# Kernel optimization log

Measured on AMD Instinct MI355X. Metric: run time of the kernel, lower is better.

## Reference

```python
"""Hybrid streaming-encoder trunk: 4 interleaved layers.

Even layers use an S5-style diagonal complex state-space mixer. Odd layers use a
short gated causal convolution mixer. Every layer then applies a 4-head
cross-attention into 256 memory tokens and a squared-ReLU MLP. Each sub-layer is
pre-RMSNorm with a plain residual add, and one final RMSNorm closes the stack.

Inputs:
  x   (BATCH, SEQ, D_MODEL) float32  residual stream
  mem (BATCH, 256, D_MODEL) float32  fixed memory tokens
  plus per-layer parameters, stacked along a leading layer axis.
Output:
  (BATCH, SEQ, D_MODEL)
"""
import math
import jax, jax.numpy as jnp
from jax import lax

D_MODEL = 1024
BATCH = 8
SEQ = 4096
DEPTH = 4

CHUNK = 64
N_MEM = 256
N_MIXERS = 2
SSM_GROUP = 16
SSM_GROUPS = D_MODEL // SSM_GROUP
SSM_STATE = 64
DT_MIN = 1e-3
DT_MAX = 1e-1
CONV_WIDTH = 3
XATTN_HEADS = 4
XATTN_HEAD_DIM = D_MODEL // XATTN_HEADS
MLP_HIDDEN = 4 * D_MODEL
N_SSM_LAYERS = (DEPTH + 1) // 2
N_CONV_LAYERS = DEPTH // 2
NORM_EPS = 1e-6


def _rms_norm(x, g):
    x32 = x.astype(jnp.float32)
    y = x32 * lax.rsqrt(jnp.mean(x32 * x32, axis=-1, keepdims=True) + NORM_EPS)
    return (y * g.astype(jnp.float32)).astype(x.dtype)


def _diag_combine(left, right):
    a1, b1 = left
    a2, b2 = right
    return a1 * a2, a2 * b1 + b2


def _s5_mixer(h, a_re, a_im, log_dt, b_re, b_im, c_re, c_im, d_skip, w_glu):
    """S5 MIMO diagonal ssm per 16-channel group, ZOH discretisation, then GELU + GLU.
    h: (B, S, D). a_*: (G, P). log_dt: (G,). b_*: (G, P, 16). c_*: (G, 16, P)."""
    bsz, seq, dm = h.shape
    n_chunks = seq // CHUNK
    f32 = jnp.float32
    u = h.astype(f32)
    lam = lax.complex(a_re.astype(f32), a_im.astype(f32))
    dt = jnp.exp(log_dt.astype(f32))[:, None]
    a_bar = jnp.exp(lam * dt)
    b = lax.complex(b_re.astype(f32), b_im.astype(f32))
    b_bar = ((a_bar - 1.0) / lam)[:, :, None] * b
    c = lax.complex(c_re.astype(f32), c_im.astype(f32))
    u_chunks = u.reshape(bsz, n_chunks, CHUNK, SSM_GROUPS, SSM_GROUP).transpose(1, 0, 2, 3, 4)
    a_seq = jnp.broadcast_to(a_bar, (CHUNK, bsz, SSM_GROUPS, SSM_STATE))

    def chunk_step(state, u_c):
        bu = jnp.einsum('bcgh,gph->cbgp', u_c.astype(jnp.complex64), b_bar)
        bu = bu.at[0].add(a_bar * state)
        _, states = lax.associative_scan(_diag_combine, (a_seq, bu), axis=0)
        y_c = jnp.einsum('cbgp,ghp->bcgh', states, c).real
        return states[-1], y_c

    state0 = jnp.zeros((bsz, SSM_GROUPS, SSM_STATE), jnp.complex64)
    _, ys = lax.scan(chunk_step, state0, u_chunks)
    y = ys.transpose(1, 0, 2, 3, 4).reshape(bsz, seq, dm) + d_skip.astype(f32) * u
    y = jax.nn.gelu(y).astype(h.dtype)
    val, gate = jnp.split(y @ w_glu, 2, axis=-1)
    return val * jax.nn.sigmoid(gate)


def _short_conv_mixer(h, w_in, conv_w, w_out):
    """y = W_out( B * causal_depthwise_conv3( C * V ) ), where [B | C | V] = h @ w_in."""
    dm = h.shape[-1]
    gate_b, gate_c, v = jnp.split(h @ w_in, 3, axis=-1)
    z = gate_c * v
    z = lax.conv_general_dilated(
        z, conv_w[:, None, :].astype(z.dtype), window_strides=(1,),
        padding=[(CONV_WIDTH - 1, 0)], dimension_numbers=('NWC', 'WIO', 'NWC'),
        feature_group_count=dm)
    return (gate_b * z) @ w_out


def _memory_cross_attention(h, mem_n, w_q, w_kv, w_o):
    bsz, seq, dm = h.shape
    n_mem = mem_n.shape[1]
    q = (h @ w_q).reshape(bsz, seq, XATTN_HEADS, XATTN_HEAD_DIM)
    k, v = jnp.split(mem_n @ w_kv, 2, axis=-1)
    k = k.reshape(bsz, n_mem, XATTN_HEADS, XATTN_HEAD_DIM)
    v = v.reshape(bsz, n_mem, XATTN_HEADS, XATTN_HEAD_DIM)
    s = jnp.einsum('bqhd,bkhd->bhqk', q.astype(jnp.float32), k.astype(jnp.float32)) * (XATTN_HEAD_DIM ** -0.5)
    p = jax.nn.softmax(s, axis=-1)
    o = jnp.einsum('bhqk,bkhd->bqhd', p, v.astype(jnp.float32)).reshape(bsz, seq, dm)
    return o.astype(h.dtype) @ w_o


def _sqrelu_mlp(h, w1, w2):
    a = jax.nn.relu(h @ w1)
    return (a * a) @ w2


def setup_inputs(seed: int = 0) -> dict:
    key = jax.random.key(seed)
    ks = jax.random.split(key, 24)
    f32 = jnp.float32
    D, G, P, H = D_MODEL, SSM_GROUPS, SSM_STATE, SSM_GROUP
    Ls, Lc = N_SSM_LAYERS, N_CONV_LAYERS

    def nrm(k, shape, scale):
        return jax.random.normal(k, shape, f32) * scale

    def gain(k, shape):
        return 1.0 + 0.02 * jax.random.normal(k, shape, f32)

    a_im_base = jnp.pi * jnp.arange(P, dtype=f32)
    return {
        "x": jax.random.normal(ks[0], (BATCH, SEQ, D), f32),
        "mem": jax.random.normal(ks[1], (BATCH, N_MEM, D), f32),
        "mem_norm_g": gain(ks[2], (D,)),
        "mix_norm_g": gain(ks[3], (DEPTH, D)),
        "xattn_norm_g": gain(ks[4], (DEPTH, D)),
        "mlp_norm_g": gain(ks[5], (DEPTH, D)),
        "s5_a_re": -0.5 + 0.01 * jax.random.normal(ks[6], (Ls, G, P), f32),
        "s5_a_im": a_im_base + 0.01 * jax.random.normal(ks[7], (Ls, G, P), f32),
        "s5_log_dt": jax.random.uniform(ks[8], (Ls, G), f32, math.log(DT_MIN), math.log(DT_MAX)),
        "s5_b_re": nrm(ks[9], (Ls, G, P, H), (2.0 * H) ** -0.5),
        "s5_b_im": nrm(ks[10], (Ls, G, P, H), (2.0 * H) ** -0.5),
        "s5_c_re": nrm(ks[11], (Ls, G, H, P), P ** -0.5),
        "s5_c_im": nrm(ks[12], (Ls, G, H, P), P ** -0.5),
        "s5_d": nrm(ks[13], (Ls, D), 1.0),
        "s5_w_glu": nrm(ks[14], (Ls, D, 2 * D), D ** -0.5),
        "conv_w_in": nrm(ks[15], (Lc, D, 3 * D), D ** -0.5),
        "conv_w": nrm(ks[16], (Lc, CONV_WIDTH, D), CONV_WIDTH ** -0.5),
        "conv_w_out": nrm(ks[17], (Lc, D, D), D ** -0.5),
        "xa_w_q": nrm(ks[18], (DEPTH, D, D), D ** -0.5),
        "xa_w_kv": nrm(ks[19], (DEPTH, D, 2 * D), D ** -0.5),
        "xa_w_o": nrm(ks[20], (DEPTH, D, D), D ** -0.5),
        "mlp_w1": nrm(ks[21], (DEPTH, D, MLP_HIDDEN), D ** -0.5),
        "mlp_w2": nrm(ks[22], (DEPTH, MLP_HIDDEN, D), MLP_HIDDEN ** -0.5),
        "final_norm_g": gain(ks[23], (D,)),
    }


def reference(x, mem, mem_norm_g, mix_norm_g, xattn_norm_g, mlp_norm_g,
              s5_a_re, s5_a_im, s5_log_dt, s5_b_re, s5_b_im, s5_c_re, s5_c_im,
              s5_d, s5_w_glu, conv_w_in, conv_w, conv_w_out,
              xa_w_q, xa_w_kv, xa_w_o, mlp_w1, mlp_w2, final_norm_g):
    mem_n = _rms_norm(mem, mem_norm_g)
    for i in range(DEPTH):
        h = _rms_norm(x, mix_norm_g[i])
        j = i // N_MIXERS
        if i % N_MIXERS == 0:
            x = x + _s5_mixer(h, s5_a_re[j], s5_a_im[j], s5_log_dt[j], s5_b_re[j], s5_b_im[j],
                              s5_c_re[j], s5_c_im[j], s5_d[j], s5_w_glu[j])
        else:
            x = x + _short_conv_mixer(h, conv_w_in[j], conv_w[j], conv_w_out[j])
        x = x + _memory_cross_attention(_rms_norm(x, xattn_norm_g[i]), mem_n,
                                        xa_w_q[i], xa_w_kv[i], xa_w_o[i])
        x = x + _sqrelu_mlp(_rms_norm(x, mlp_norm_g[i]), mlp_w1[i], mlp_w2[i])
    return _rms_norm(x, final_norm_g)
```

## Files before the change

kernel.hip:

```cpp
#include <hip/hip_runtime.h>
#include <hip/hip_cooperative_groups.h>
#include <cstdio>
#include <cstdint>
namespace cg = cooperative_groups;

namespace pg8 {
#define PG8_LAS __attribute__((address_space(3)))
typedef unsigned short bf16_t;
typedef short bf16x8 __attribute__((ext_vector_type(8)));
typedef float f32x4 __attribute__((ext_vector_type(4)));
typedef unsigned u32x4 __attribute__((ext_vector_type(4)));
typedef unsigned u32x2 __attribute__((ext_vector_type(2)));
constexpr int BM = 256, BK = 64, HALF = 128, HTB = HALF * BK * 2  , STAGE_BYTES = 8 * HTB, NXCD = 8, WGM = 8;

__host__ __device__ __forceinline__ int lds_byte(int r, int c) { const int st = (r >> 4) * 2 + (c >> 5), rr = r & 15, cc = c & 31, ob = rr * 64 + cc * 2; return st * 1024 + (ob ^ (((ob >> 9) & 1) << 5)); }
__host__ __device__ __forceinline__ void stage_rc(int b, int& R, int& C) { const int st = b / 1024, sb = b % 1024, swz = sb ^ (((sb >> 9) & 1) << 5); R = (st >> 1) * 16 + swz / 64; C = (st & 1) * 32 + (swz % 64) / 2; }
__host__ __device__ __forceinline__ int perm32(int rho) { const int n = rho >> 4, i = rho & 15; return 8 * (i >> 2) + 4 * n + (i & 3); }

struct Unit { int pm, pn; };

struct Order {
    int nM, nN, nwg, G, c; const char* A; const char* B; long am, an, bn, bb, bg;
    __device__ __forceinline__ bool next(int i, Unit& u) const {
        const long L = (long)i * G + c; if (L >= nwg) return false;
// ... 23 lines not shown
    bf16_t* o0; bf16_t* o1; const float* f0; const float* f1; float* f2; const bf16_t* b0;
    const unsigned long long* sin; unsigned long long* sout;
    __device__ __forceinline__ void operator()(const f32x4 (&acc)[2][2][4][2], const Unit& u, int wr, int wc, int fr, int fq) const {
        const int r0 = u.pm * 256 + wr * 64 + fr;
        const int cw = wc * 32 + 8 * fq;
        if (mode == M_STORE || mode == M_SCALE || mode == M_UP) {
#pragma unroll
            for (int ai = 0; ai < 2; ++ai)
#pragma unroll
                for (int m = 0; m < 4; ++m) { const int row = r0 + ai * 128 + m * 16; float rs = 1.0f;
                    if (mode != M_STORE) rs = __builtin_amdgcn_rsqf((float)sin[row] * (1.0f / (1024.0f * 1048576.0f)) + 1e-6f) * mul;
                    bf16_t* rowp = o0 + (size_t)row * ldc + u.pn * 256 + cw;
#pragma unroll
                    for (int bj = 0; bj < 2; ++bj) { f32x4 v0 = acc[ai][bj][m][0] * rs, v1 = acc[ai][bj][m][1] * rs;
                        if (mode == M_UP) {
#pragma unroll
                            for (int j = 0; j < 4; ++j) { const float a = fmaxf(v0[j], 0.f), b = fmaxf(v1[j], 0.f); v0[j] = a * a; v1[j] = b * b; } }
                        *(u32x4*)(rowp + bj * 128) = pack8(v0, v1); } }
        } else if (mode == M_CONVIN) {
#pragma unroll
            for (int ai = 0; ai < 2; ++ai)
#pragma unroll
                for (int m = 0; m < 4; ++m) { const int row = r0 + ai * 128 + m * 16;
                    const float rs = __builtin_amdgcn_rsqf((float)sin[row] * (1.0f / (1024.0f * 1048576.0f)) + 1e-6f);
                    if (u.pn < 4) { bf16_t* rowp = o0 + (size_t)row * 1024 + u.pn * 256 + cw;
#pragma unroll
                        for (int bj = 0; bj < 2; ++bj) *(u32x4*)(rowp + bj * 128) = pack8(acc[ai][bj][m][0] * rs, acc[ai][bj][m][1] * rs);
                    } else { bf16_t* rowp = o1 + (size_t)row * 1024 + (u.pn - 4) * 128 + cw; const float r2 = rs * rs;
                        *(u32x4*)rowp = pack8(acc[ai][0][m][0] * acc[ai][1][m][0] * r2, acc[ai][0][m][1] * acc[ai][1][m][1] * r2); } }
        } else if (mode == M_RES) {
#pragma unroll
            for (int ai = 0; ai < 2; ++ai)
#pragma unroll
                for (int m = 0; m < 4; ++m) { const int row = r0 + ai * 128 + m * 16; const size_t off = (size_t)row * 1024 + u.pn * 256 + cw; float ssq = 0.f;
#pragma unroll
                    for (int bj = 0; bj < 2; ++bj) { const f32x4 x0 = *(const f32x4*)(f0 + off + bj * 128), x1 = *(const f32x4*)(f0 + off + bj * 128 + 4);
                        const f32x4 v0 = acc[ai][bj][m][0] + x0, v1 = acc[ai][bj][m][1] + x1;
                        *(f32x4*)(f2 + off + bj * 128) = v0; *(f32x4*)(f2 + off + bj * 128 + 4) = v1;
                        ssq += (v0[0] * v0[0] + v0[1] * v0[1]) + (v0[2] * v0[2] + v0[3] * v0[3]) + (v1[0] * v1[0] + v1[1] * v1[1]) + (v1[2] * v1[2] + v1[3] * v1[3]);
                        if (o0) { const f32x4 g0 = *(const f32x4*)(f1 + u.pn * 256 + bj * 128 + cw), g1 = *(const f32x4*)(f1 + u.pn * 256 + bj * 128 + cw + 4); *(u32x4*)(o0 + off + bj * 128) = pack8(v0 * g0, v1 * g1); } }
                    if (sout) { ssq += __shfl_xor(ssq, 16); ssq += __shfl_xor(ssq, 32); if (fq == 0) atomicAdd(sout + row, (unsigned long long)(ssq * 1048576.0f + 0.5f)); } }
        } else if (mode == M_GLU) {
            f32x4 g[2];
#pragma unroll
            for (int n = 0; n < 2; ++n) g[n] = *(const f32x4*)(f1 + u.pn * 128 + cw + 4 * n);
#pragma unroll
            for (int ai = 0; ai < 2; ++ai)
#pragma unroll
                for (int m = 0; m < 4; ++m) { const int row = r0 + ai * 128 + m * 16; const size_t off = (size_t)row * 1024 + u.pn * 128 + cw;
                    f32x4 v[2]; float ssq = 0.f;
#pragma unroll
                    for (int n = 0; n < 2; ++n) { const f32x4 x = *(const f32x4*)(f0 + off + 4 * n); const f32x4 val = acc[ai][0][m][n], gate = acc[ai][1][m][n];
#pragma unroll
                        for (int j = 0; j < 4; ++j) { const float sg = __builtin_amdgcn_rcpf(1.0f + __builtin_amdgcn_exp2f(-1.4426950409f * gate[j])); v[n][j] = x[j] + val[j] * sg; ssq += v[n][j] * v[n][j]; }
                        *(f32x4*)(f2 + off + 4 * n) = v[n]; }
                    *(u32x4*)(o0 + off) = pack8(v[0] * g[0], v[1] * g[1]);
                    ssq += __shfl_xor(ssq, 16); ssq += __shfl_xor(ssq, 32); if (fq == 0) atomicAdd(sout + row, (unsigned long long)(ssq * 1048576.0f + 0.5f)); }
        } else if (mode == M_P) {
#pragma unroll
            for (int ai = 0; ai < 2; ++ai)
#pragma unroll
                for (int m = 0; m < 4; ++m) { const int row = r0 + ai * 128 + m * 16; bf16_t* rowp = o0 + (size_t)row * 1024 + u.pn * 256 + cw; float s = 0.f;
#pragma unroll
                    for (int bj = 0; bj < 2; ++bj) { f32x4 v0, v1;
#pragma unroll
                        for (int j = 0; j < 4; ++j) { v0[j] = __builtin_amdgcn_exp2f(acc[ai][bj][m][0][j]); v1[j] = __builtin_amdgcn_exp2f(acc[ai][bj][m][1][j]); s += v0[j] + v1[j]; }
                        *(u32x4*)(rowp + bj * 128) = pack8(v0, v1); }
                    s += __shfl_xor(s, 16); s += __shfl_xor(s, 32); if (fq == 0) atomicAdd(sout + (size_t)row * 4 + u.pn, (unsigned long long)(s * 65536.0f + 0.5f)); }
        } else if (mode == M_O) {
#pragma unroll
            for (int ai = 0; ai < 2; ++ai)
#pragma unroll
                for (int m = 0; m < 4; ++m) { const int row = r0 + ai * 128 + m * 16; const float inv = 65536.0f / (float)sin[(size_t)row * 4 + u.pn];
                    bf16_t* rowp = o0 + (size_t)row * 1024 + u.pn * 256 + cw;
#pragma unroll
                    for (int bj = 0; bj < 2; ++bj) *(u32x4*)(rowp + bj * 128) = pack8(acc[ai][bj][m][0] * inv, acc[ai][bj][m][1] * inv); }
        } else if (mode == M_G) {
#pragma unroll
            for (int ai = 0; ai < 2; ++ai)
#pragma unroll
                for (int m = 0; m < 4; ++m) { float* p = f2 + (size_t)(r0 + ai * 128 + m * 16) * 128 + cw;
                    *(f32x4*)p = acc[ai][0][m][0]; *(f32x4*)(p + 4) = acc[ai][0][m][1]; }
        } else {
            const int b = u.pm >> 6, g = u.pm & 63, ho0 = (fq & 1) * 8;
            const f32x4 d0 = *(const f32x4*)(f1 + g * 16 + ho0), d1 = *(const f32x4*)(f1 + g * 16 + ho0 + 4);
#pragma unroll
            for (int ai = 0; ai < 2; ++ai)
#pragma unroll
                for (int m = 0; m < 4; ++m) { const int c = ai * 128 + wr * 64 + m * 16 + fr;
// ... 132 lines not shown
constexpr int SG = 64, SP = 64, SH = 16, CL = 16, NCH = SEQ / CL;
constexpr int KX = CL * SH + 2 * SP;
constexpr float EPS = 1e-6f;
constexpr int NWAVES = 8, NTHR = 512;
constexpr int LDS_BYTES = 147456;

constexpr size_t MiB = 1u << 20;
constexpr size_t WS_SS = 0;
constexpr size_t WS_L = 4 * MiB;
constexpr size_t WS_ZERO_BYTES = 8 * MiB;
constexpr size_t WS_TAB = 8 * MiB;
constexpr size_t WS_F = 9 * MiB;
constexpr size_t WS_W2X = 14 * MiB;
constexpr size_t WS_MEMN = 26 * MiB;
constexpr size_t WS_KB = 30 * MiB;
constexpr size_t WS_VT = 46 * MiB;
constexpr size_t WS_WGLU = 62 * MiB, WS_WIN = 70 * MiB, WS_WOUT = 82 * MiB, WS_WQ = 86 * MiB, WS_WK = 94 * MiB, WS_WV = 102 * MiB, WS_WO = 110 * MiB, WS_W1 = 118 * MiB, WS_W2 = 150 * MiB;
constexpr size_t WS_XG = 182 * MiB;
constexpr size_t WS_BIG = 246 * MiB;
constexpr size_t WS_BAR = 502 * MiB;
constexpr size_t WS_END = 503 * MiB;
constexpr size_t BG_H = 0, BG_Q = 0, BG_P = 64 * MiB, BG_BC = 0, BG_Z = 64 * MiB, BG_UC = 128 * MiB, BG_UEXT = 0, BG_G = 96 * MiB, BG_Y = 160 * MiB;

struct Args { const float* in[24]; float* out; unsigned char* ws; };

__device__ __forceinline__ float wave_sum(float v) {
#pragma unroll
    for (int o = 1; o < 64; o <<= 1) v += __shfl_xor(v, o);
    return v;
}
__device__ __forceinline__ unsigned f2bf(float f) { unsigned u = __float_as_uint(f); return (u + 0x7fffu + ((u >> 16) & 1u)) >> 16; }
__device__ __forceinline__ unsigned pk2(float lo, float hi) { return f2bf(lo) | (f2bf(hi) << 16); }

__device__ __forceinline__ void transpose_item(const float* W, int K, int N, bf16_t* drow0, int k0, int n0, LAS float* scr, int lane) {
#pragma unroll 8
    for (int i = 0; i < 32; ++i) { const int kk = 2 * i + (lane >> 5); scr[kk * 33 + (lane & 31)] = W[(size_t)(k0 + kk) * N + n0 + (lane & 31)]; }
    asm volatile("s_waitcnt lgkmcnt(0)" ::: "memory");
    const int c = lane & 7;
#pragma unroll
    for (int j = 0; j < 4; ++j) { const int n = (lane >> 3) + 8 * j; const LAS float* s = scr + (8 * c) * 33 + n;
        u32x4 o; o.x = pk2(s[0 * 33], s[1 * 33]); o.y = pk2(s[2 * 33], s[3 * 33]); o.z = pk2(s[4 * 33], s[5 * 33]); o.w = pk2(s[6 * 33], s[7 * 33]);
        *(u32x4*)(drow0 + (size_t)n * K + k0 + 8 * c) = o; }
    asm volatile("s_waitcnt lgkmcnt(0)" ::: "memory");
}

__device__ __forceinline__ void rms_row(const float* xrow, const float* gain, int lane, f32x4 (&v)[4]) {
    const f32x4* xr = (const f32x4*)xrow + lane; const f32x4* gr = (const f32x4*)gain + lane; float s = 0.f;
#pragma unroll
    for (int j = 0; j < 4; ++j) { v[j] = xr[64 * j]; s += (v[j][0] * v[j][0] + v[j][1] * v[j][1]) + (v[j][2] * v[j][2] + v[j][3] * v[j][3]); }
    const float rstd = 1.0f / sqrtf(wave_sum(s) * (1.0f / D) + EPS);
#pragma unroll
    for (int j = 0; j < 4; ++j) v[j] = v[j] * rstd * gr[64 * j];
}

__device__ __forceinline__ void norm_chunk_to_uext(const float* x, const float* gain, bf16_t* uext, int ci, LAS unsigned char* lds, int wave, int lane) {
    const int b = ci >> 8, c = ci & 255; const size_t t0 = (size_t)b * SEQ + c * CL;
    constexpr int PITCH = 2064;
#pragma unroll
    for (int r = 0; r < 2; ++r) { const int tok = r * 8 + wave; f32x4 v[4]; rms_row(x + (t0 + tok) * D, gain, lane, v);
#pragma unroll
        for (int j = 0; j < 4; ++j) { u32x2 w; w.x = pk2(v[j][0], v[j][1]); w.y = pk2(v[j][2], v[j][3]); *(LAS u32x2*)(lds + tok * PITCH + (4 * lane + 256 * j) * 2) = w; } }
    __syncthreads();
    const int l32 = lane & 31, tk = l32 >> 1, half = l32 & 1;
#pragma unroll
    for (int gi = 0; gi < 8; gi += 2) { const int g = wave * 8 + gi + (lane >> 5);
        const u32x4 w = *(const LAS u32x4*)(lds + tk * PITCH + (g * 16 + half * 8) * 2);
        *(u32x4*)(uext + ((size_t)(b * 64 + g) * 256 + c) * KX + tk * 16 + half * 8) = w; }
    __syncthreads();
}

struct SsmIn { const float *a_re, *a_im, *log_dt, *b_re, *b_im, *c_re, *c_im; unsigned char* ws; };
__device__ __forceinline__ void build_ssm(const SsmIn& a, int j, int g, LAS unsigned char* lds, int tid) {
    typedef float f32x2 __attribute__((ext_vector_type(2)));
    LAS f32x2* pw = (LAS f32x2*)lds;
    LAS f32x2* bb = (LAS f32x2*)(lds + 8704);
    LAS f32x2* cc = (LAS f32x2*)(lds + 16896);
    LAS float* kk = (LAS float*)(lds + 25088);
    const float* a_re = a.a_re + (size_t)(j * SG + g) * SP; const float* a_im = a.a_im + (size_t)(j * SG + g) * SP;
    const float dt = expf(a.log_dt[j * SG + g]);
    const float* b_re = a.b_re + (size_t)(j * SG + g) * SP * SH; const float* b_im = a.b_im + (size_t)(j * SG + g) * SP * SH;
    const float* c_re = a.c_re + (size_t)(j * SG + g) * SH * SP; const float* c_im = a.c_im + (size_t)(j * SG + g) * SH * SP;
    if (tid < 64) { const float are = a_re[tid], aim = a_im[tid];
        for (int k = 0; k <= 16; ++k) { const float mag = expf(are * dt * (float)k); double ang = (double)aim * (double)dt * (double)k; ang -= 6.283185307179586 * rint(ang * 0.15915494309189535);
            float sn, cs; sincosf((float)ang, &sn, &cs); pw[k * 64 + tid] = (f32x2){mag * cs, mag * sn}; }
        const float mag = expf(are * dt * 1024.0f); double ang = (double)aim * (double)dt * 1024.0; ang -= 6.283185307179586 * rint(ang * 0.15915494309189535);
        float sn, cs; sincosf((float)ang, &sn, &cs);
        f32x4 t; t[0] = pw[16 * 64 + tid].x; t[1] = pw[16 * 64 + tid].y; t[2] = mag * cs; t[3] = mag * sn;
        *(f32x4*)(a.ws + WS_TAB + ((size_t)g * 64 + tid) * 16) = t; }
    __syncthreads();
    for (int idx = tid; idx < 1024; idx += NTHR) { const int p = idx >> 4;
        const float are = a_re[p], aim = a_im[p]; const f32x2 ab = pw[64 + p];
        const float nr = ab.x - 1.0f, ni = ab.y, den = 1.0f / (are * are + aim * aim);
        const float qr = (nr * are + ni * aim) * den, qi = (ni * are - nr * aim) * den;
        const float br = b_re[idx], bi = b_im[idx];
// ... 86 lines not shown
    asm volatile("s_waitcnt vmcnt(0)" ::: "memory");
    __syncthreads();
    if (threadIdx.x == 0) {
        unsigned* bar = b.bar;
        __builtin_amdgcn_s_waitcnt(0);
        unsigned nloc = b.st[0], nx = b.st[1];
        if (nloc == 0u) { xcd_barrier_complete(bar, b.x, nloc, nx); b.st[0] = nloc; b.st[1] = nx; }
        const unsigned old = xb_add(&bar[XB_XSUB(b.x)], 1u);
        const unsigned gen = old / nloc;
        if (old + 1u == (gen + 1u) * nloc) {
            __builtin_amdgcn_fence(__ATOMIC_RELEASE, "agent");
            asm volatile("s_waitcnt vmcnt(0)" ::: "memory");
            const unsigned og = xb_add(&bar[XB_TOP], 1u);
            const unsigned tg = og / nx;
            if (og + 1u == (tg + 1u) * nx) xb_add(&bar[XB_TOPGEN], 1u);
            else XB_SPIN(xb_ld(&bar[XB_TOPGEN]) == tg, bar);
            __builtin_amdgcn_fence(__ATOMIC_ACQUIRE, "agent");
            xb_add(&bar[XB_XGEN(b.x)], 1u);
            asm volatile("s_waitcnt vmcnt(0)" ::: "memory");
        } else {
            XB_SPIN(xb_ld(&bar[XB_XGEN(b.x)]) == gen, bar);
            __builtin_amdgcn_fence(__ATOMIC_ACQUIRE, "agent");
            asm volatile("s_waitcnt vmcnt(0)" ::: "memory");
        }
    }
    __syncthreads();
}

enum { PH_P0 = 0, PH_KVK, PH_KVV, PH_SSM1, PH_SCAN, PH_SSM3, PH_GLU, PH_Q, PH_SP, PH_OV, PH_WO, PH_UP, PH_DOWN, PH_CONVIN, PH_CONV, PH_CONVOUT, PH_NORM2, PH_FINAL };
constexpr int NPROG = 43;
#ifndef PROBE_REP_MASK
#define PROBE_REP_MASK 0u
#endif
#ifndef PROBE_SYNC_REP
#define PROBE_SYNC_REP 1
#endif

__global__ void __launch_bounds__(NTHR, 2) mega_fwd(Args a) {
    extern __shared__ __attribute__((aligned(16))) unsigned char lds_raw[];
    cg::grid_group grid = cg::this_grid();
    LAS unsigned char* lds = (LAS unsigned char*)lds_raw;
    const int Gn = gridDim.x, bx = blockIdx.x, wave0 = __builtin_amdgcn_readfirstlane((int)(threadIdx.x >> 6));
    const int vcu = (Gn % 8 == 0) ? (bx % 8) * (Gn / 8) + bx / 8 : bx;
    const int NGW = Gn * NWAVES;
#define AS4 __attribute__((address_space(4)))
    { unsigned char* ws = a.ws;
    if (threadIdx.x < 8) ((LAS unsigned*)(lds + 131072 + 64))[threadIdx.x] = 0u;
    __syncthreads();
    (void)xcd_barrier_post((unsigned*)(ws + WS_BAR), (volatile LAS unsigned*)(lds + 131072 + 64)); }

#pragma nounroll
    for (int pi = 0; pi < NPROG; ++pi) {
        int ph, l = 0;
        if (pi < 3) ph = pi;
        else { int q = pi - 3;
            if (q == 19) ph = PH_NORM2; else if (q == 39) ph = PH_FINAL;
            else { if (q >= 20) { q -= 20; l = 2; } int r = q; if (q >= 10) { r = q - 10; l += 1; }
                if (l & 1) ph = (r < 3) ? PH_CONVIN + r : PH_Q + (r - 3); else ph = (r < 4) ? PH_SSM1 + r : PH_Q + (r - 4); } }
        const int j = l >> 1;
        const AS4 char* kp = (const AS4 char*)__builtin_amdgcn_kernarg_segment_ptr(); asm volatile("" : "+s"(kp));
#define INP(k) (*(const float* const AS4*)(kp + 8 * (k)))
        unsigned char* const ws = *(unsigned char* const AS4*)(kp + 200);
        float* const xres = *(float* const AS4*)(kp + 192);
        bf16_t* const XG = (bf16_t*)(ws + WS_XG);
        unsigned char* const big = ws + WS_BIG;
        int lanev = (int)__builtin_amdgcn_mbcnt_hi(~0u, __builtin_amdgcn_mbcnt_lo(~0u, 0u)); asm volatile("" : "+v"(lanev));
        const int lane = lanev, wave = wave0, tid = wave * 64 + lane, gw = vcu * NWAVES + wave;
        bool is_gemm = true, do_sync = true, local_seam = false;
        pg8::Order S; pg8::Epi E; int lda = D, ldb = D, K = D;
        S.G = Gn; S.c = bx; S.an = 0; S.bb = 0; S.bg = 0; S.nM = T / 256; S.nN = 4; S.A = nullptr; S.B = nullptr; S.am = 256L * D * 2; S.bn = 256L * D * 2;
        E.mode = pg8::M_STORE; E.ldc = D; E.mul = 1.0f; E.o0 = nullptr; E.o1 = nullptr; E.f0 = nullptr; E.f1 = nullptr; E.f2 = nullptr; E.b0 = nullptr; E.sin = nullptr; E.sout = nullptr;
        unsigned long long* const SSb = (unsigned long long*)(ws + WS_SS); unsigned long long* const Lb = (unsigned long long*)(ws + WS_L) + (size_t)l * T * 4;
        switch (ph) {
        case PH_P0: { is_gemm = false;
            { f32x4* z = (f32x4*)ws; const f32x4 zero = {0.f, 0.f, 0.f, 0.f}; for (int i = bx * NTHR + tid; i < (int)(WS_ZERO_BYTES / 16); i += Gn * NTHR) z[i] = zero; }
            LAS float* scr = (LAS float*)(lds + wave * 8448);
            for (int it = gw; it < 30720; it += NGW) {
                int r = it, idx, K_ = 1024, N_ = 1024, typ; const float* src;
                if (r < 2048) { idx = r >> 10; r &= 1023; src = INP(14) + (size_t)idx * 1024 * 2048; N_ = 2048; typ = 0; }
                else if ((r -= 2048) < 3072) { idx = r / 1536; r %= 1536; src = INP(15) + (size_t)idx * 1024 * 3072; N_ = 3072; typ = 1; }
                else if ((r -= 3072) < 1024) { idx = r >> 9; r &= 511; src = INP(17) + (size_t)idx * 1024 * 1024; typ = 2; }
                else if ((r -= 1024) < 2048) { idx = r >> 9; r &= 511; src = INP(18) + (size_t)idx * 1024 * 1024; typ = 3; }
                else if ((r -= 2048) < 4096) { idx = r >> 10; r &= 1023; src = INP(19) + (size_t)idx * 1024 * 2048; N_ = 2048; typ = 4; }
                else if ((r -= 4096) < 2048) { idx = r >> 9; r &= 511; src = INP(20) + (size_t)idx * 1024 * 1024; typ = 5; }
                else if ((r -= 2048) < 8192) { idx = r >> 11; r &= 2047; src = INP(21) + (size_t)idx * 1024 * 4096; N_ = 4096; typ = 6; }
                else { r -= 8192; idx = r >> 11; r &= 2047; src = INP(22) + (size_t)idx * 4096 * 1024; K_ = 4096; typ = 7; }
                const int nblk = N_ / 32, kb = r / nblk, nb = r % nblk, k0 = 64 * kb, n0 = 32 * nb; bf16_t* dst;
                switch (typ) {
                case 0: { const int n1 = n0 & 1023, row = (n1 >> 7) * 256 + (n0 >= 1024 ? 128 : 0) + (n1 & 127); dst = (bf16_t*)(ws + WS_WGLU) + ((size_t)idx * 2048 + row) * 1024; } break;
                case 1: { int row; if (n0 < 1024) row = n0; else { const int n1 = (n0 - 1024) & 1023; row = 1024 + (n1 >> 7) * 256 + (n0 >= 2048 ? 128 : 0) + (n1 & 127); } dst = (bf16_t*)(ws + WS_WIN) + ((size_t)idx * 3072 + row) * 1024; } break;
                case 2: dst = (bf16_t*)(ws + WS_WOUT) + ((size_t)idx * 1024 + n0) * 1024; break;
                case 3: dst = (bf16_t*)(ws + WS_WQ) + ((size_t)idx * 1024 + n0) * 1024; break;
                case 4: dst = (n0 < 1024) ? (bf16_t*)(ws + WS_WK) + ((size_t)idx * 1024 + n0) * 1024 : (bf16_t*)(ws + WS_WV) + ((size_t)idx * 1024 + n0 - 1024) * 1024; break;
                case 5: dst = (bf16_t*)(ws + WS_WO) + ((size_t)idx * 1024 + n0) * 1024; break;
                case 6: dst = (bf16_t*)(ws + WS_W1) + ((size_t)idx * 4096 + n0) * 1024; break;
                default: dst = (bf16_t*)(ws + WS_W2) + ((size_t)idx * 1024 + n0) * 4096; break;
                }
                transpose_item(src, K_, N_, dst, k0, n0, scr, lane);
            }
            for (int m = gw; m < BATCH * NMEM; m += NGW) { f32x4 v[4]; rms_row(INP(1) + (size_t)m * D, INP(2), lane, v); u32x2* o = (u32x2*)((bf16_t*)(ws + WS_MEMN) + (size_t)m * D) + lane;
#pragma unroll
                for (int jj = 0; jj < 4; ++jj) { u32x2 w; w.x = pk2(v[jj][0], v[jj][1]); w.y = pk2(v[jj][2], v[jj][3]); o[64 * jj] = w; } }
            __syncthreads();
            for (int ci = bx; ci < BATCH * NCH; ci += Gn) norm_chunk_to_uext(INP(0), INP(3), (bf16_t*)(big + BG_UEXT), ci, lds, wave, lane);
            { SsmIn si{INP(6), INP(7), INP(8), INP(9), INP(10), INP(11), INP(12), ws}; for (int g = bx; g < SG; g += Gn) build_ssm(si, 0, g, lds, tid); }
        } break;
        case PH_KVK: S.nM = BATCH * NMEM / 256; S.nN = 16; S.A = (const char*)(ws + WS_MEMN); S.B = (const char*)(ws + WS_WK); E.o0 = (bf16_t*)(ws + WS_KB); E.ldc = 4096; do_sync = false; break;
        case PH_KVV: S.nM = 16; S.nN = BATCH * NMEM / 256; S.A = (const char*)(ws + WS_WV); S.B = (const char*)(ws + WS_MEMN); E.o0 = (bf16_t*)(ws + WS_VT); E.ldc = 2048; S.c = (bx + Gn / 2) % Gn; do_sync = false; break;
        case PH_SSM1: S.nM = BATCH * SG; S.nN = 1; S.A = (const char*)(big + BG_UEXT); S.am = 256L * KX * 2; S.B = (const char*)(ws + WS_F); S.bn = 0; S.bg = 128L * 256 * 2; lda = KX; ldb = 256; K = 256;
            E.mode = pg8::M_G; E.f2 = (float*)(big + BG_G); local_seam = true; break;
        case PH_SCAN: is_gemm = false; local_seam = true; S.nM = BATCH * SG; S.nN = 1; S.nwg = S.nM; ssm_scan(ws, lds, S, wave, lane); break;
        case PH_SSM3: S.nM = BATCH * SG; S.nN = 1; S.A = (const char*)(big + BG_UEXT); S.am = 256L * KX * 2; S.B = (const char*)(ws + WS_W2X); S.bn = 0; S.bg = 256L * KX * 2; lda = KX; ldb = KX; K = KX;
            E.mode = pg8::M_Y; E.o0 = (bf16_t*)(big + BG_Y); E.b0 = (const bf16_t*)(big + BG_UEXT); E.f1 = INP(13) + (size_t)j * D; break;
        case PH_GLU: S.nN = 8; S.A = (const char*)(big + BG_Y); S.B = (const char*)(ws + WS_WGLU + (size_t)j * 2048 * 1024 * 2);
            E.mode = pg8::M_GLU; E.f0 = (l == 0) ? INP(0) : xres; E.f2 = xres; E.o0 = XG; E.f1 = INP(4) + (size_t)l * D; E.sout = SSb + (size_t)(l * 3 + 1) * T; break;
        case PH_Q: S.A = (const char*)XG; S.B = (const char*)(ws + WS_WQ + (size_t)l * 1024 * 1024 * 2);
            E.mode = pg8::M_SCALE; E.o0 = (bf16_t*)(big + BG_Q); E.sin = SSb + (size_t)(l * 3 + 1) * T; E.mul = 0.0625f * 1.4426950409f; local_seam = true; break;
        case PH_SP: S.A = (const char*)(big + BG_Q); S.an = 256 * 2; S.B = (const char*)(ws + WS_KB + (size_t)l * 1024 * 2); S.bn = 256 * 2; S.bb = 256L * 4096 * 2; ldb = 4096; K = 256;
            E.mode = pg8::M_P; E.o0 = (bf16_t*)(big + BG_P); E.sout = Lb; local_seam = true; break;
        case PH_OV: S.A = (const char*)(big + BG_P); S.an = 256 * 2; S.B = (const char*)(ws + WS_VT + (size_t)l * 1024 * 2048 * 2); S.bn = 256L * 2048 * 2; S.bb = 256 * 2; ldb = 2048; K = 256;
            E.mode = pg8::M_O; E.o0 = (bf16_t*)(big + BG_Q); E.sin = Lb; break;
        case PH_WO: S.A = (const char*)(big + BG_Q); S.B = (const char*)(ws + WS_WO + (size_t)l * 1024 * 1024 * 2);
            E.mode = pg8::M_RES; E.f0 = xres; E.f2 = xres; E.o0 = XG; E.f1 = INP(5) + (size_t)l * D; E.sout = SSb + (size_t)(l * 3 + 2) * T; break;
        case PH_UP: S.nN = 16; S.A = (const char*)XG; S.B = (const char*)(ws + WS_W1 + (size_t)l * 4096 * 1024 * 2);
            E.mode = pg8::M_UP; E.o0 = (bf16_t*)(big + BG_H); E.ldc = FF; E.sin = SSb + (size_t)(l * 3 + 2) * T; break;
        case PH_DOWN: S.A = (const char*)(big + BG_H); S.am = 256L * FF * 2; S.B = (const char*)(ws + WS_W2 + (size_t)l * 4096 * 1024 * 2); S.bn = 256L * FF * 2; lda = FF; ldb = FF; K = FF;
            E.mode = pg8::M_RES; E.f0 = xres; E.f2 = xres;
            if ((l & 1) == 0) { E.o0 = XG; E.f1 = INP(3) + (size_t)(l + 1) * D; E.sout = SSb + (size_t)((l + 1) * 3) * T; } break;
        case PH_CONVIN: S.nN = 12; S.A = (const char*)XG; S.B = (const char*)(ws + WS_WIN + (size_t)j * 3072 * 1024 * 2);
            E.mode = pg8::M_CONVIN; E.o0 = (bf16_t*)(big + BG_BC); E.o1 = (bf16_t*)(big + BG_Z); E.sin = SSb + (size_t)(l * 3) * T; break;
        case PH_CONV: { is_gemm = false;
            const bf16_t* Bc = (const bf16_t*)(big + BG_BC); const bf16_t* Z = (const bf16_t*)(big + BG_Z); bf16_t* Uc = (bf16_t*)(big + BG_UC); const float* cw = INP(16) + (size_t)j * 3 * D;
            for (int i = bx * NTHR + tid; i < T * 128; i += Gn * NTHR) { const int t = i >> 7, c8 = (i & 127) * 8, tl = t & (SEQ - 1); const size_t off = (size_t)t * D + c8;
                const u32x4 z0 = *(const u32x4*)(Z + off), bv = *(const u32x4*)(Bc + off); u32x4 z1 = {0u, 0u, 0u, 0u}, z2 = {0u, 0u, 0u, 0u};
                if (tl >= 1) z1 = *(const u32x4*)(Z + off - D); if (tl >= 2) z2 = *(const u32x4*)(Z + off - 2 * D);
                f32x4 o0, o1;
#pragma unroll
                for (int q = 0; q < 4; ++q) { const int cc = c8 + 2 * q;
                    const float w0a = cw[cc], w0b = cw[cc + 1], w1a = cw[D + cc], w1b = cw[D + cc + 1], w2a = cw[2 * D + cc], w2b = cw[2 * D + cc + 1];
                    const float ra = pg8::bf_lo(bv[q]) * (w0a * pg8::bf_lo(z2[q]) + w1a * pg8::bf_lo(z1[q]) + w2a * pg8::bf_lo(z0[q]));
                    const float rb = pg8::bf_hi(bv[q]) * (w0b * pg8::bf_hi(z2[q]) + w1b * pg8::bf_hi(z1[q]) + w2b * pg8::bf_hi(z0[q]));
                    if (q < 2) { o0[2 * q] = ra; o0[2 * q + 1] = rb; } else { o1[2 * (q - 2)] = ra; o1[2 * (q - 2) + 1] = rb; } }
                *(u32x4*)(Uc + off) = pg8::pack8(o0, o1); }
        } break;
        case PH_CONVOUT: S.A = (const char*)(big + BG_UC); S.B = (const char*)(ws + WS_WOUT + (size_t)j * 1024 * 1024 * 2);
            E.mode = pg8::M_RES; E.f0 = xres; E.f2 = xres; E.o0 = XG; E.f1 = INP(4) + (size_t)l * D; E.sout = SSb + (size_t)(l * 3 + 1) * T; break;
        case PH_NORM2: is_gemm = false;
            for (int ci = bx; ci < BATCH * NCH; ci += Gn) norm_chunk_to_uext(xres, INP(3) + 2 * D, (bf16_t*)(big + BG_UEXT), ci, lds, wave, lane);
            { SsmIn si{INP(6), INP(7), INP(8), INP(9), INP(10), INP(11), INP(12), ws}; for (int g = bx; g < SG; g += Gn) build_ssm(si, 1, g, lds, tid); }
            break;
        default: is_gemm = false;
            for (int m = gw; m < T; m += NGW) { f32x4 v[4]; rms_row(xres + (size_t)m * D, INP(23), lane, v); f32x4* o = (f32x4*)(xres + (size_t)m * D) + lane;
#pragma unroll
                for (int jj = 0; jj < 4; ++jj) o[64 * jj] = v[jj]; }
            do_sync = false; break;
        }
        S.nwg = S.nM * S.nN;
        if (is_gemm) { const int nrep = ((PROBE_REP_MASK >> ph) & 1u) ? 2 : 1;
#pragma nounroll
            for (int rp = 0; rp < nrep; ++rp) pg8::gemm_phase<pg8::Epi, pg8::Order, true, true>(lds, lda, ldb, K, S, E, tid); }
        if (do_sync) {
            if (local_seam) {
                asm volatile("s_waitcnt vmcnt(0)" ::: "memory"); __builtin_amdgcn_fence(__ATOMIC_ACQUIRE, "agent"); asm volatile("s_waitcnt vmcnt(0)" ::: "memory"); __syncthreads();
            } else if (pi == 0) {
                __builtin_amdgcn_fence(__ATOMIC_RELEASE, "agent"); asm volatile("s_waitcnt vmcnt(0)" ::: "memory");
#pragma nounroll
                for (int sr = 0; sr < PROBE_SYNC_REP; ++sr) grid.sync();
                __builtin_amdgcn_fence(__ATOMIC_ACQUIRE, "agent"); asm volatile("s_waitcnt vmcnt(0)" ::: "memory");
            } else {
#pragma nounroll
                for (int sr = 0; sr < PROBE_SYNC_REP; ++sr) { unsigned* barp = (unsigned*)(ws + WS_BAR); XcdBarrier xb; xb.bar = barp; xb.x = xb_xcc_id(); xb.st = (volatile LAS unsigned*)(lds + 131072 + 64); xcd_barrier(xb); }
            }
        }
    }
}

extern "C" void kernel_launch(void* const* d_in, const int* in_sizes, int n_in, void* d_out, int out_size, void* d_ws, size_t ws_size, hipStream_t stream) {
    static int grid = 0;
    if (grid == 0) {
        if (n_in != 24 || out_size != T * D || ws_size < WS_END) { fprintf(stderr, "kernel_launch: unexpected shapes (n_in %d out %d ws %zu)\n", n_in, out_size, ws_size); grid = -1; return; }
        int dev = 0, cus = 0, per_cu = 0;
        (void)hipGetDevice(&dev); (void)hipDeviceGetAttribute(&cus, hipDeviceAttributeMultiprocessorCount, dev);
        if (hipFuncSetAttribute((const void*)mega_fwd, hipFuncAttributeMaxDynamicSharedMemorySize, LDS_BYTES) != hipSuccess) { fprintf(stderr, "kernel_launch: hipFuncSetAttribute failed\n"); grid = -1; return; }
        if (hipOccupancyMaxActiveBlocksPerMultiprocessor(&per_cu, (const void*)mega_fwd, NTHR, LDS_BYTES) != hipSuccess || per_cu < 1) { (void)hipGetLastError(); per_cu = 1; }
        grid = cus * per_cu;
// ... 12 lines not shown
```

Baseline: 5.071 ms.

## Keep residual stream in bf16 and fold RMSNorm gains into weights

The fp32 residual stream (read and write per residual epilogue) is replaced by a single bf16 buffer that is updated in place. The per-column RMSNorm gains are folded into the transposed weights during preprocessing, so epilogues no longer multiply by the gain. The weight transpose now issues batched nontemporal loads. Norm and final-output paths read the bf16 residual. This roughly halves residual traffic per GEMM epilogue, but accumulating the residual in bf16 across layers risks accuracy loss. Probe repetition macros are also added.

```diff
diff --git a/kernel.hip b/kernel.hip
--- a/kernel.hip
+++ b/kernel.hip
@@ -79,29 +79,27 @@
 #pragma unroll
             for (int ai = 0; ai < 2; ++ai)
 #pragma unroll
-                for (int m = 0; m < 4; ++m) { const int row = r0 + ai * 128 + m * 16; const size_t off = (size_t)row * 1024 + u.pn * 256 + cw; float ssq = 0.f;
-#pragma unroll
-                    for (int bj = 0; bj < 2; ++bj) { const f32x4 x0 = *(const f32x4*)(f0 + off + bj * 128), x1 = *(const f32x4*)(f0 + off + bj * 128 + 4);
-                        const f32x4 v0 = acc[ai][bj][m][0] + x0, v1 = acc[ai][bj][m][1] + x1;
-                        *(f32x4*)(f2 + off + bj * 128) = v0; *(f32x4*)(f2 + off + bj * 128 + 4) = v1;
+                for (int m = 0; m < 4; ++m) { const int row = r0 + ai * 128 + m * 16; bf16_t* xp = o0 + (size_t)row * 1024 + u.pn * 256 + cw; float ssq = 0.f;
+#pragma unroll
+                    for (int bj = 0; bj < 2; ++bj) { const u32x4 xw = *(const u32x4*)(xp + bj * 128);
+                        f32x4 v0 = acc[ai][bj][m][0], v1 = acc[ai][bj][m][1];
+                        v0[0] += bf_lo(xw.x); v0[1] += bf_hi(xw.x); v0[2] += bf_lo(xw.y); v0[3] += bf_hi(xw.y); v1[0] += bf_lo(xw.z); v1[1] += bf_hi(xw.z); v1[2] += bf_lo(xw.w); v1[3] += bf_hi(xw.w);
                         ssq += (v0[0] * v0[0] + v0[1] * v0[1]) + (v0[2] * v0[2] + v0[3] * v0[3]) + (v1[0] * v1[0] + v1[1] * v1[1]) + (v1[2] * v1[2] + v1[3] * v1[3]);
-                        if (o0) { const f32x4 g0 = *(const f32x4*)(f1 + u.pn * 256 + bj * 128 + cw), g1 = *(const f32x4*)(f1 + u.pn * 256 + bj * 128 + cw + 4); *(u32x4*)(o0 + off + bj * 128) = pack8(v0 * g0, v1 * g1); } }
+                        *(u32x4*)(xp + bj * 128) = pack8(v0, v1); }
                     if (sout) { ssq += __shfl_xor(ssq, 16); ssq += __shfl_xor(ssq, 32); if (fq == 0) atomicAdd(sout + row, (unsigned long long)(ssq * 1048576.0f + 0.5f)); } }
         } else if (mode == M_GLU) {
-            f32x4 g[2];
-#pragma unroll
-            for (int n = 0; n < 2; ++n) g[n] = *(const f32x4*)(f1 + u.pn * 128 + cw + 4 * n);
 #pragma unroll
             for (int ai = 0; ai < 2; ++ai)
 #pragma unroll
                 for (int m = 0; m < 4; ++m) { const int row = r0 + ai * 128 + m * 16; const size_t off = (size_t)row * 1024 + u.pn * 128 + cw;
                     f32x4 v[2]; float ssq = 0.f;
-#pragma unroll
-                    for (int n = 0; n < 2; ++n) { const f32x4 x = *(const f32x4*)(f0 + off + 4 * n); const f32x4 val = acc[ai][0][m][n], gate = acc[ai][1][m][n];
-#pragma unroll
-                        for (int j = 0; j < 4; ++j) { const float sg = __builtin_amdgcn_rcpf(1.0f + __builtin_amdgcn_exp2f(-1.4426950409f * gate[j])); v[n][j] = x[j] + val[j] * sg; ssq += v[n][j] * v[n][j]; }
-                        *(f32x4*)(f2 + off + 4 * n) = v[n]; }
-                    *(u32x4*)(o0 + off) = pack8(v[0] * g[0], v[1] * g[1]);
+                    if (f0) { v[0] = *(const f32x4*)(f0 + off); v[1] = *(const f32x4*)(f0 + off + 4); }
+                    else { const u32x4 xw = *(const u32x4*)(o0 + off); v[0] = (f32x4){bf_lo(xw.x), bf_hi(xw.x), bf_lo(xw.y), bf_hi(xw.y)}; v[1] = (f32x4){bf_lo(xw.z), bf_hi(xw.z), bf_lo(xw.w), bf_hi(xw.w)}; }
+#pragma unroll
+                    for (int n = 0; n < 2; ++n) { const f32x4 val = acc[ai][0][m][n], gate = acc[ai][1][m][n];
+#pragma unroll
+                        for (int j = 0; j < 4; ++j) { const float sg = __builtin_amdgcn_rcpf(1.0f + __builtin_amdgcn_exp2f(-1.4426950409f * gate[j])); v[n][j] += val[j] * sg; ssq += v[n][j] * v[n][j]; } }
+                    *(u32x4*)(o0 + off) = pack8(v[0], v[1]);
                     ssq += __shfl_xor(ssq, 16); ssq += __shfl_xor(ssq, 32); if (fq == 0) atomicAdd(sout + row, (unsigned long long)(ssq * 1048576.0f + 0.5f)); }
         } else if (mode == M_P) {
 #pragma unroll
@@ -300,9 +298,15 @@
 __device__ __forceinline__ unsigned f2bf(float f) { unsigned u = __float_as_uint(f); return (u + 0x7fffu + ((u >> 16) & 1u)) >> 16; }
 __device__ __forceinline__ unsigned pk2(float lo, float hi) { return f2bf(lo) | (f2bf(hi) << 16); }
 
-__device__ __forceinline__ void transpose_item(const float* W, int K, int N, bf16_t* drow0, int k0, int n0, LAS float* scr, int lane) {
-#pragma unroll 8
-    for (int i = 0; i < 32; ++i) { const int kk = 2 * i + (lane >> 5); scr[kk * 33 + (lane & 31)] = W[(size_t)(k0 + kk) * N + n0 + (lane & 31)]; }
+__device__ __forceinline__ void transpose_item(const float* W, int K, int N, bf16_t* drow0, int k0, int n0, const float* gain, LAS float* scr, int lane) {
+    const float gl = gain ? gain[k0 + lane] : 1.0f;
+    float wv[32];
+    const float* wp = W + (size_t)(k0 + (lane >> 5)) * N + n0 + (lane & 31);
+#pragma unroll
+    for (int i = 0; i < 32; ++i) wv[i] = __builtin_nontemporal_load(wp + (size_t)(2 * i) * N);
+    asm volatile("" ::: "memory");
+#pragma unroll
+    for (int i = 0; i < 32; ++i) { const int kk = 2 * i + (lane >> 5); scr[kk * 33 + (lane & 31)] = wv[i] * __shfl(gl, kk); }
     asm volatile("s_waitcnt lgkmcnt(0)" ::: "memory");
     const int c = lane & 7;
 #pragma unroll
@@ -321,13 +325,34 @@
     for (int j = 0; j < 4; ++j) v[j] = v[j] * rstd * gr[64 * j];
 }
 
-__device__ __forceinline__ void norm_chunk_to_uext(const float* x, const float* gain, bf16_t* uext, int ci, LAS unsigned char* lds, int wave, int lane) {
+__device__ __forceinline__ void rms_row_bf(const bf16_t* xrow, const float* gain, int lane, f32x4 (&v)[4]) {
+    const u32x2* xr = (const u32x2*)xrow + lane; const f32x4* gr = (const f32x4*)gain + lane; float s = 0.f;
+#pragma unroll
+    for (int j = 0; j < 4; ++j) { const u32x2 w = xr[64 * j]; v[j] = (f32x4){pg8::bf_lo(w.x), pg8::bf_hi(w.x), pg8::bf_lo(w.y), pg8::bf_hi(w.y)}; s += (v[j][0] * v[j][0] + v[j][1] * v[j][1]) + (v[j][2] * v[j][2] + v[j][3] * v[j][3]); }
+    const float rstd = 1.0f / sqrtf(wave_sum(s) * (1.0f / D) + EPS);
+#pragma unroll
+    for (int j = 0; j < 4; ++j) v[j] = v[j] * rstd * gr[64 * j];
+}
+
+template <bool BF> __device__ __forceinline__ void norm_chunk_to_uext(const void* x, const float* gain, bf16_t* uext, int ci, LAS unsigned char* lds, int wave, int lane) {
     const int b = ci >> 8, c = ci & 255; const size_t t0 = (size_t)b * SEQ + c * CL;
     constexpr int PITCH = 2064;
-#pragma unroll
-    for (int r = 0; r < 2; ++r) { const int tok = r * 8 + wave; f32x4 v[4]; rms_row(x + (t0 + tok) * D, gain, lane, v);
-#pragma unroll
-        for (int j = 0; j < 4; ++j) { u32x2 w; w.x = pk2(v[j][0], v[j][1]); w.y = pk2(v[j][2], v[j][3]); *(LAS u32x2*)(lds + tok * PITCH + (4 * lane + 256 * j) * 2) = w; } }
+    f32x4 vv[2][4];
+#pragma unroll
+    for (int r = 0; r < 2; ++r) { const int tok = r * 8 + wave;
+        if (BF) { const u32x2* xr = (const u32x2*)((const bf16_t*)x + (t0 + tok) * D) + lane;
+#pragma unroll
+            for (int j = 0; j < 4; ++j) { const u32x2 w = xr[64 * j]; vv[r][j] = (f32x4){pg8::bf_lo(w.x), pg8::bf_hi(w.x), pg8::bf_lo(w.y), pg8::bf_hi(w.y)}; } }
+        else { const f32x4* xr = (const f32x4*)((const float*)x + (t0 + tok) * D) + lane;
+#pragma unroll
+            for (int j = 0; j < 4; ++j) vv[r][j] = xr[64 * j]; } }
+#pragma unroll
+    for (int r = 0; r < 2; ++r) { const int tok = r * 8 + wave; float ss = 0.f; const f32x4* gr = (const f32x4*)gain + lane;
+#pragma unroll
+        for (int j = 0; j < 4; ++j) ss += (vv[r][j][0] * vv[r][j][0] + vv[r][j][1] * vv[r][j][1]) + (vv[r][j][2] * vv[r][j][2] + vv[r][j][3] * vv[r][j][3]);
+        const float rstd = 1.0f / sqrtf(wave_sum(ss) * (1.0f / D) + EPS);
+#pragma unroll
+        for (int j = 0; j < 4; ++j) { const f32x4 v = vv[r][j] * rstd * gr[64 * j]; u32x2 w; w.x = pk2(v[0], v[1]); w.y = pk2(v[2], v[3]); *(LAS u32x2*)(lds + tok * PITCH + (4 * lane + 256 * j) * 2) = w; } }
     __syncthreads();
     const int l32 = lane & 31, tk = l32 >> 1, half = l32 & 1;
 #pragma unroll
@@ -480,6 +505,9 @@
 #ifndef PROBE_REP_MASK
 #define PROBE_REP_MASK 0u
 #endif
+#ifndef PROBE_P0_PARTS
+#define PROBE_P0_PARTS 0u
+#endif
 #ifndef PROBE_SYNC_REP
 #define PROBE_SYNC_REP 1
 #endif
@@ -519,19 +547,24 @@
         S.G = Gn; S.c = bx; S.an = 0; S.bb = 0; S.bg = 0; S.nM = T / 256; S.nN = 4; S.A = nullptr; S.B = nullptr; S.am = 256L * D * 2; S.bn = 256L * D * 2;
         E.mode = pg8::M_STORE; E.ldc = D; E.mul = 1.0f; E.o0 = nullptr; E.o1 = nullptr; E.f0 = nullptr; E.f1 = nullptr; E.f2 = nullptr; E.b0 = nullptr; E.sin = nullptr; E.sout = nullptr;
         unsigned long long* const SSb = (unsigned long long*)(ws + WS_SS); unsigned long long* const Lb = (unsigned long long*)(ws + WS_L) + (size_t)l * T * 4;
+        const int nrep_ng = ((PROBE_REP_MASK >> ph) & 1u) ? 2 : 1;
+#pragma nounroll
+        for (int rpn = 0; rpn < nrep_ng; ++rpn)
         switch (ph) {
         case PH_P0: { is_gemm = false;
             { f32x4* z = (f32x4*)ws; const f32x4 zero = {0.f, 0.f, 0.f, 0.f}; for (int i = bx * NTHR + tid; i < (int)(WS_ZERO_BYTES / 16); i += Gn * NTHR) z[i] = zero; }
             LAS float* scr = (LAS float*)(lds + wave * 8448);
+#pragma nounroll
+            for (int rq = 0; rq < ((PROBE_P0_PARTS & 1u) ? 2 : 1); ++rq)
             for (int it = gw; it < 30720; it += NGW) {
-                int r = it, idx, K_ = 1024, N_ = 1024, typ; const float* src;
+                int r = it, idx, K_ = 1024, N_ = 1024, typ; const float* src; const float* gain = nullptr;
                 if (r < 2048) { idx = r >> 10; r &= 1023; src = INP(14) + (size_t)idx * 1024 * 2048; N_ = 2048; typ = 0; }
-                else if ((r -= 2048) < 3072) { idx = r / 1536; r %= 1536; src = INP(15) + (size_t)idx * 1024 * 3072; N_ = 3072; typ = 1; }
+                else if ((r -= 2048) < 3072) { idx = r / 1536; r %= 1536; src = INP(15) + (size_t)idx * 1024 * 3072; N_ = 3072; typ = 1; gain = INP(3) + (size_t)(2 * idx + 1) * D; }
                 else if ((r -= 3072) < 1024) { idx = r >> 9; r &= 511; src = INP(17) + (size_t)idx * 1024 * 1024; typ = 2; }
-                else if ((r -= 1024) < 2048) { idx = r >> 9; r &= 511; src = INP(18) + (size_t)idx * 1024 * 1024; typ = 3; }
+                else if ((r -= 1024) < 2048) { idx = r >> 9; r &= 511; src = INP(18) + (size_t)idx * 1024 * 1024; typ = 3; gain = INP(4) + (size_t)idx * D; }
                 else if ((r -= 2048) < 4096) { idx = r >> 10; r &= 1023; src = INP(19) + (size_t)idx * 1024 * 2048; N_ = 2048; typ = 4; }
                 else if ((r -= 4096) < 2048) { idx = r >> 9; r &= 511; src = INP(20) + (size_t)idx * 1024 * 1024; typ = 5; }
-                else if ((r -= 2048) < 8192) { idx = r >> 11; r &= 2047; src = INP(21) + (size_t)idx * 1024 * 4096; N_ = 4096; typ = 6; }
+                else if ((r -= 2048) < 8192) { idx = r >> 11; r &= 2047; src = INP(21) + (size_t)idx * 1024 * 4096; N_ = 4096; typ = 6; gain = INP(5) + (size_t)idx * D; }
                 else { r -= 8192; idx = r >> 11; r &= 2047; src = INP(22) + (size_t)idx * 4096 * 1024; K_ = 4096; typ = 7; }
                 const int nblk = N_ / 32, kb = r / nblk, nb = r % nblk, k0 = 64 * kb, n0 = 32 * nb; bf16_t* dst;
                 switch (typ) {
@@ -544,14 +577,16 @@
                 case 6: dst = (bf16_t*)(ws + WS_W1) + ((size_t)idx * 4096 + n0) * 1024; break;
                 default: dst = (bf16_t*)(ws + WS_W2) + ((size_t)idx * 1024 + n0) * 4096; break;
                 }
-                transpose_item(src, K_, N_, dst, k0, n0, scr, lane);
+                transpose_item(src, K_, N_, dst, k0, n0, gain, scr, lane);
             }
             for (int m = gw; m < BATCH * NMEM; m += NGW) { f32x4 v[4]; rms_row(INP(1) + (size_t)m * D, INP(2), lane, v); u32x2* o = (u32x2*)((bf16_t*)(ws + WS_MEMN) + (size_t)m * D) + lane;
 #pragma unroll
                 for (int jj = 0; jj < 4; ++jj) { u32x2 w; w.x = pk2(v[jj][0], v[jj][1]); w.y = pk2(v[jj][2], v[jj][3]); o[64 * jj] = w; } }
             __syncthreads();
-            for (int ci = bx; ci < BATCH * NCH; ci += Gn) norm_chunk_to_uext(INP(0), INP(3), (bf16_t*)(big + BG_UEXT), ci, lds, wave, lane);
-            { SsmIn si{INP(6), INP(7), INP(8), INP(9), INP(10), INP(11), INP(12), ws}; for (int g = bx; g < SG; g += Gn) build_ssm(si, 0, g, lds, tid); }
+#pragma nounroll
+            for (int rq = 0; rq < ((PROBE_P0_PARTS & 2u) ? 2 : 1); ++rq)
+            for (int ci = bx; ci < BATCH * NCH; ci += Gn) norm_chunk_to_uext<false>(INP(0), INP(3), (bf16_t*)(big + BG_UEXT), ci, lds, wave, lane);
+            { SsmIn si{INP(6), INP(7), INP(8), INP(9), INP(10), INP(11), INP(12), ws}; for (int rq = 0; rq < ((PROBE_P0_PARTS & 4u) ? 2 : 1); ++rq) for (int g = bx; g < SG; g += Gn) build_ssm(si, 0, g, lds, tid); }
         } break;
         case PH_KVK: S.nM = BATCH * NMEM / 256; S.nN = 16; S.A = (const char*)(ws + WS_MEMN); S.B = (const char*)(ws + WS_WK); E.o0 = (bf16_t*)(ws + WS_KB); E.ldc = 4096; do_sync = false; break;
         case PH_KVV: S.nM = 16; S.nN = BATCH * NMEM / 256; S.A = (const char*)(ws + WS_WV); S.B = (const char*)(ws + WS_MEMN); E.o0 = (bf16_t*)(ws + WS_VT); E.ldc = 2048; S.c = (bx + Gn / 2) % Gn; do_sync = false; break;
@@ -561,7 +596,7 @@
         case PH_SSM3: S.nM = BATCH * SG; S.nN = 1; S.A = (const char*)(big + BG_UEXT); S.am = 256L * KX * 2; S.B = (const char*)(ws + WS_W2X); S.bn = 0; S.bg = 256L * KX * 2; lda = KX; ldb = KX; K = KX;
             E.mode = pg8::M_Y; E.o0 = (bf16_t*)(big + BG_Y); E.b0 = (const bf16_t*)(big + BG_UEXT); E.f1 = INP(13) + (size_t)j * D; break;
         case PH_GLU: S.nN = 8; S.A = (const char*)(big + BG_Y); S.B = (const char*)(ws + WS_WGLU + (size_t)j * 2048 * 1024 * 2);
-            E.mode = pg8::M_GLU; E.f0 = (l == 0) ? INP(0) : xres; E.f2 = xres; E.o0 = XG; E.f1 = INP(4) + (size_t)l * D; E.sout = SSb + (size_t)(l * 3 + 1) * T; break;
+            E.mode = pg8::M_GLU; E.f0 = (l == 0) ? INP(0) : nullptr; E.o0 = XG; E.sout = SSb + (size_t)(l * 3 + 1) * T; break;
         case PH_Q: S.A = (const char*)XG; S.B = (const char*)(ws + WS_WQ + (size_t)l * 1024 * 1024 * 2);
             E.mode = pg8::M_SCALE; E.o0 = (bf16_t*)(big + BG_Q); E.sin = SSb + (size_t)(l * 3 + 1) * T; E.mul = 0.0625f * 1.4426950409f; local_seam = true; break;
         case PH_SP: S.A = (const char*)(big + BG_Q); S.an = 256 * 2; S.B = (const char*)(ws + WS_KB + (size_t)l * 1024 * 2); S.bn = 256 * 2; S.bb = 256L * 4096 * 2; ldb = 4096; K = 256;
@@ -569,12 +604,12 @@
         case PH_OV: S.A = (const char*)(big + BG_P); S.an = 256 * 2; S.B = (const char*)(ws + WS_VT + (size_t)l * 1024 * 2048 * 2); S.bn = 256L * 2048 * 2; S.bb = 256 * 2; ldb = 2048; K = 256;
             E.mode = pg8::M_O; E.o0 = (bf16_t*)(big + BG_Q); E.sin = Lb; break;
         case PH_WO: S.A = (const char*)(big + BG_Q); S.B = (const char*)(ws + WS_WO + (size_t)l * 1024 * 1024 * 2);
-            E.mode = pg8::M_RES; E.f0 = xres; E.f2 = xres; E.o0 = XG; E.f1 = INP(5) + (size_t)l * D; E.sout = SSb + (size_t)(l * 3 + 2) * T; break;
+            E.mode = pg8::M_RES; E.o0 = XG; E.sout = SSb + (size_t)(l * 3 + 2) * T; break;
         case PH_UP: S.nN = 16; S.A = (const char*)XG; S.B = (const char*)(ws + WS_W1 + (size_t)l * 4096 * 1024 * 2);
             E.mode = pg8::M_UP; E.o0 = (bf16_t*)(big + BG_H); E.ldc = FF; E.sin = SSb + (size_t)(l * 3 + 2) * T; break;
         case PH_DOWN: S.A = (const char*)(big + BG_H); S.am = 256L * FF * 2; S.B = (const char*)(ws + WS_W2 + (size_t)l * 4096 * 1024 * 2); S.bn = 256L * FF * 2; lda = FF; ldb = FF; K = FF;
-            E.mode = pg8::M_RES; E.f0 = xres; E.f2 = xres;
-            if ((l & 1) == 0) { E.o0 = XG; E.f1 = INP(3) + (size_t)(l + 1) * D; E.sout = SSb + (size_t)((l + 1) * 3) * T; } break;
+            E.mode = pg8::M_RES; E.o0 = XG;
+            if ((l & 1) == 0) E.sout = SSb + (size_t)((l + 1) * 3) * T; break;
         case PH_CONVIN: S.nN = 12; S.A = (const char*)XG; S.B = (const char*)(ws + WS_WIN + (size_t)j * 3072 * 1024 * 2);
             E.mode = pg8::M_CONVIN; E.o0 = (bf16_t*)(big + BG_BC); E.o1 = (bf16_t*)(big + BG_Z); E.sin = SSb + (size_t)(l * 3) * T; break;
         case PH_CONV: { is_gemm = false;
@@ -592,13 +627,13 @@
                 *(u32x4*)(Uc + off) = pg8::pack8(o0, o1); }
         } break;
         case PH_CONVOUT: S.A = (const char*)(big + BG_UC); S.B = (const char*)(ws + WS_WOUT + (size_t)j * 1024 * 1024 * 2);
-            E.mode = pg8::M_RES; E.f0 = xres; E.f2 = xres; E.o0 = XG; E.f1 = INP(4) + (size_t)l * D; E.sout = SSb + (size_t)(l * 3 + 1) * T; break;
+            E.mode = pg8::M_RES; E.o0 = XG; E.sout = SSb + (size_t)(l * 3 + 1) * T; break;
         case PH_NORM2: is_gemm = false;
-            for (int ci = bx; ci < BATCH * NCH; ci += Gn) norm_chunk_to_uext(xres, INP(3) + 2 * D, (bf16_t*)(big + BG_UEXT), ci, lds, wave, lane);
+            for (int ci = bx; ci < BATCH * NCH; ci += Gn) norm_chunk_to_uext<true>(XG, INP(3) + 2 * D, (bf16_t*)(big + BG_UEXT), ci, lds, wave, lane);
             { SsmIn si{INP(6), INP(7), INP(8), INP(9), INP(10), INP(11), INP(12), ws}; for (int g = bx; g < SG; g += Gn) build_ssm(si, 1, g, lds, tid); }
             break;
         default: is_gemm = false;
-            for (int m = gw; m < T; m += NGW) { f32x4 v[4]; rms_row(xres + (size_t)m * D, INP(23), lane, v); f32x4* o = (f32x4*)(xres + (size_t)m * D) + lane;
+            for (int m = gw; m < T; m += NGW) { f32x4 v[4]; rms_row_bf(XG + (size_t)m * D, INP(23), lane, v); f32x4* o = (f32x4*)(xres + (size_t)m * D) + lane;
 #pragma unroll
                 for (int jj = 0; jj < 4; ++jj) o[64 * jj] = v[jj]; }
             do_sync = false; break;
```

Result: faster. 4.620 ms (-8.9%).
